# Kernel optimization log

Hardware: AMD Instinct MI355X
Metric: run time of the kernel (lower is better)

## Reference

```python
import math
import jax, jax.numpy as jnp
from jax import lax

D_MODEL = 2048
BATCH = 16
SEQ = 2048
DEPTH = 2

CHUNK = 64
EPS = 1e-6
NEG_INF = -1e30
ROPE_THETA = 500000.0

N_HEADS_A = 8
HEAD_DIM = 128
ROT_DIM = HEAD_DIM // 4
N_IDX_HEADS = 8
IDX_DIM = 64
IDX_ROT_DIM = IDX_DIM // 4
TOPK_MAX = 256
Q_BLOCK = 128
WIDTH_A = N_HEADS_A * HEAD_DIM

WIDTH_B = D_MODEL // 4
SSM_GROUP = 16
N_SSM_GROUPS = WIDTH_B // SSM_GROUP
SSM_STATE = 64

WIDTH_C = D_MODEL // 4
POOL_WINDOWS = (2, 4, 8, 16)
POOL_GROUP = WIDTH_C // 4

N_BRANCH = 3

D_FF = 5504
CONV_WIDTH = 3

Q_W = WIDTH_A
K_W = HEAD_DIM
V_W = HEAD_DIM
QI_W = N_IDX_HEADS * IDX_DIM
KI_W = IDX_DIM
WI_W = N_IDX_HEADS
U_W = WIDTH_B
P_W = WIDTH_C
IN_SPLITS = (Q_W, Q_W + K_W, Q_W + K_W + V_W, Q_W + K_W + V_W + QI_W,
             Q_W + K_W + V_W + QI_W + KI_W, Q_W + K_W + V_W + QI_W + KI_W + WI_W,
             Q_W + K_W + V_W + QI_W + KI_W + WI_W + U_W)
D_IN = Q_W + K_W + V_W + QI_W + KI_W + WI_W + U_W + P_W


def rms_norm(x, g):
    xf = x.astype(jnp.float32)
    y = xf * lax.rsqrt(jnp.mean(xf * xf, axis=-1, keepdims=True) + EPS)
    return (y * g.astype(jnp.float32)).astype(x.dtype)


def partial_rope(x, pos, rot_dim):
    half = rot_dim // 2
    inv_freq = ROPE_THETA ** (-jnp.arange(half, dtype=jnp.float32) * (2.0 / rot_dim))
    ang = pos.astype(jnp.float32)[..., None] * inv_freq
    cos = jnp.cos(ang)[:, :, None, :]
    sin = jnp.sin(ang)[:, :, None, :]
    xf = x.astype(jnp.float32)
    x1 = xf[..., :half]
    x2 = xf[..., half:rot_dim]
    out = jnp.concatenate([x1 * cos - x2 * sin, x2 * cos + x1 * sin, xf[..., rot_dim:]], axis=-1)
    return out.astype(x.dtype)


def dsa_attention(q, k, v, qi, ki, wi, n_topk):
    B, L, H, dh = q.shape
    nb = L // Q_BLOCK
    key_pos = jnp.arange(L)
    kf = k.astype(jnp.float32)
    vf = v.astype(jnp.float32)
    kif = ki.astype(jnp.float32)

    def block(args):
        bi, qb, qib, wib = args
        qpos = bi * Q_BLOCK + jnp.arange(Q_BLOCK)
        limit = (qpos // CHUNK + 1) * CHUNK
        admissible = key_pos[None, :] < limit[:, None]
        s = jnp.einsum('bqhd,bsd->bqhs', qib.astype(jnp.float32), kif) * (IDX_DIM ** -0.5)
        idx_score = jnp.einsum('bqhs,bqh->bqs', jax.nn.relu(s), wib.astype(jnp.float32))
        idx_score = jnp.where(admissible[None], idx_score, NEG_INF)
        top_val, top_idx = lax.top_k(idx_score, n_topk)
        valid = top_val > NEG_INF * 0.5
        kg = jax.vmap(lambda kk, ii: kk[ii])(kf, top_idx)
        vg = jax.vmap(lambda vv, ii: vv[ii])(vf, top_idx)
        logits = jnp.einsum('bqhd,bqkd->bqhk', qb.astype(jnp.float32), kg) * (dh ** -0.5)
        logits = jnp.where(valid[:, :, None, :], logits, NEG_INF)
        probs = jax.nn.softmax(logits, axis=-1)
        o = jnp.einsum('bqhk,bqkd->bqhd', probs, vg)
        return o.astype(q.dtype)

    qs = q.reshape(B, nb, Q_BLOCK, H, dh).transpose(1, 0, 2, 3, 4)
    qis = qi.reshape(B, nb, Q_BLOCK, N_IDX_HEADS, IDX_DIM).transpose(1, 0, 2, 3, 4)
    wis = wi.reshape(B, nb, Q_BLOCK, N_IDX_HEADS).transpose(1, 0, 2, 3)
    out = lax.map(block, (jnp.arange(nb), qs, qis, wis))
    return out.transpose(1, 0, 2, 3, 4).reshape(B, L, H * dh)


def s5_mixer(u, a_re, a_im, b_re, b_im, c_re, c_im, d_skip, log_dt, w_glu):
    B, L, _ = u.shape
    G, P, I = N_SSM_GROUPS, SSM_STATE, SSM_GROUP
    f32 = jnp.float32
    uf = u.astype(f32).reshape(B, L, G, I)
    lam = lax.complex(a_re.astype(f32), a_im.astype(f32))
    dt = jnp.exp(log_dt.astype(f32))[:, None]
    lam_bar = jnp.exp(lam * dt)
    b_bar = ((lam_bar - 1.0) / lam)[..., None] * lax.complex(b_re.astype(f32), b_im.astype(f32))
    bu = jnp.einsum('gpi,blgi->blgp', b_bar, uf.astype(jnp.complex64))
    a_elems = jnp.broadcast_to(lam_bar, (1, L, G, P))

    def combine(left, right):
        a_l, b_l = left
        a_r, b_r = right
        return a_r * a_l, a_r * b_l + b_r

    _, states = lax.associative_scan(combine, (a_elems, bu), axis=1)
    c_t = lax.complex(c_re.astype(f32), c_im.astype(f32))
    y = jnp.einsum('gip,blgp->blgi', c_t, states).real + d_skip.astype(f32).reshape(G, I) * uf
    y = jax.nn.gelu(y.reshape(B, L, WIDTH_B))
    y = y * jax.nn.sigmoid(y @ w_glu.astype(f32))
    return y.astype(u.dtype)


def pool_mixer(p, w_pool, pool_scale):
    B, L, _ = p.shape
    pf = p.astype(jnp.float32)
    cs = jnp.pad(jnp.cumsum(pf, axis=1), ((0, 0), (1, 0), (0, 0)))
    t1 = jnp.arange(1, L + 1, dtype=jnp.float32)
    outs = []
    for g, w in enumerate(POOL_WINDOWS):
        sl = slice(g * POOL_GROUP, (g + 1) * POOL_GROUP)
        upper = cs[:, 1:, sl]
        lower = jnp.pad(cs[:, :L + 1 - w, sl], ((0, 0), (w - 1, 0), (0, 0)))
        mean = (upper - lower) / jnp.minimum(t1, float(w))[None, :, None]
        outs.append(mean - pf[:, :, sl])
    pooled = jnp.stack(outs, axis=2)
    y = jnp.einsum('blgi,gio->blgo', pooled, w_pool.astype(jnp.float32)).reshape(B, L, WIDTH_C)
    return (y * pool_scale.astype(jnp.float32)).astype(p.dtype)


def hybrid_mixer(h, positions, n_topk, w_in, g_q, g_k, a_re, a_im, b_re, b_im, c_re, c_im,
                 d_skip, log_dt, w_glu, w_pool, pool_scale, p_a, p_b, p_c, w_gate, b_gate, w_out):
    B, L, _ = h.shape
    proj = h @ w_in
    q, k, v, qi, ki, wi, u, p = jnp.split(proj, IN_SPLITS, axis=-1)
    q = partial_rope(rms_norm(q.reshape(B, L, N_HEADS_A, HEAD_DIM), g_q), positions, ROT_DIM)
    k = partial_rope(rms_norm(k, g_k)[:, :, None, :], positions, ROT_DIM)[:, :, 0]
    qi = partial_rope(qi.reshape(B, L, N_IDX_HEADS, IDX_DIM), positions, IDX_ROT_DIM)
    ki = partial_rope(ki[:, :, None, :], positions, IDX_ROT_DIM)[:, :, 0]
    o_a = dsa_attention(q, k, v, qi, ki, wi * (N_IDX_HEADS ** -0.5), n_topk)
    o_b = s5_mixer(u, a_re, a_im, b_re, b_im, c_re, c_im, d_skip, log_dt, w_glu)
    o_c = pool_mixer(p, w_pool, pool_scale)
    merged = jax.nn.sigmoid(h @ w_gate[0] + b_gate[0]) * (o_a @ p_a)
    merged = merged + jax.nn.sigmoid(h @ w_gate[1] + b_gate[1]) * (o_b @ p_b)
    merged = merged + jax.nn.sigmoid(h @ w_gate[2] + b_gate[2]) * (o_c @ p_c)
    return merged @ w_out


def conv_ffn(h, w_up, conv_w, conv_b, w_down):
    L = h.shape[1]
    a, b = jnp.split(h @ w_up, 2, axis=-1)
    a_pad = jnp.pad(a, ((0, 0), (CONV_WIDTH - 1, 0), (0, 0)))
    a_conv = conv_b + a_pad[:, 0:L] * conv_w[0]
    for j in range(1, CONV_WIDTH):
        a_conv = a_conv + a_pad[:, j:j + L] * conv_w[j]
    return (jax.nn.silu(a_conv) * b) @ w_down


def setup_inputs(seed: int = 0) -> dict:
    key = jax.random.key(seed)
    ks = jax.random.split(key, 40)
    f32 = jnp.float32
    G, P, I = N_SSM_GROUPS, SSM_STATE, SSM_GROUP

    def nrm(k, shape, scale):
        return jax.random.normal(k, shape, f32) * scale

    x = nrm(ks[0], (BATCH, SEQ, D_MODEL), 1.0)
    c = nrm(ks[1], (BATCH, D_MODEL), 1.0)
    offsets = jax.random.randint(ks[2], (BATCH, 1), 0, 64) * CHUNK
    positions = (offsets + jnp.arange(SEQ, dtype=jnp.int32)[None, :]).astype(jnp.int32)
    return {
        "x": x,
        "c": c,
        "positions": positions,
        "w_ada": nrm(ks[3], (DEPTH, D_MODEL, 6 * D_MODEL), 0.5 * D_MODEL ** -0.5),
        "b_ada": nrm(ks[4], (DEPTH, 6 * D_MODEL), 0.02),
        "g_norm1": 1.0 + nrm(ks[5], (DEPTH, D_MODEL), 0.02),
        "g_norm2": 1.0 + nrm(ks[6], (DEPTH, D_MODEL), 0.02),
        "w_in": nrm(ks[7], (DEPTH, D_MODEL, D_IN), D_MODEL ** -0.5),
        "g_q": 1.0 + nrm(ks[8], (DEPTH, HEAD_DIM), 0.02),
        "g_k": 1.0 + nrm(ks[9], (DEPTH, HEAD_DIM), 0.02),
        "a_re": -0.5 * (1.0 + nrm(ks[10], (DEPTH, G, P), 0.01)),
        "a_im": math.pi * jnp.arange(P, dtype=f32)[None, None, :] + nrm(ks[11], (DEPTH, G, P), 0.01),
        "b_re": nrm(ks[12], (DEPTH, G, P, I), (2.0 * I) ** -0.5),
        "b_im": nrm(ks[13], (DEPTH, G, P, I), (2.0 * I) ** -0.5),
        "c_re": nrm(ks[14], (DEPTH, G, I, P), (2.0 * P) ** -0.5),
        "c_im": nrm(ks[15], (DEPTH, G, I, P), (2.0 * P) ** -0.5),
        "d_skip": nrm(ks[16], (DEPTH, WIDTH_B), 1.0),
        "log_dt": jax.random.uniform(ks[17], (DEPTH, G), f32, math.log(1e-3), math.log(1e-1)),
        "w_glu": nrm(ks[18], (DEPTH, WIDTH_B, WIDTH_B), WIDTH_B ** -0.5),
        "w_pool": nrm(ks[19], (DEPTH, 4, POOL_GROUP, POOL_GROUP), POOL_GROUP ** -0.5),
        "pool_scale": 1.0 + nrm(ks[20], (DEPTH, WIDTH_C), 0.02),
        "p_a": nrm(ks[21], (DEPTH, WIDTH_A, D_MODEL), WIDTH_A ** -0.5),
        "p_b": nrm(ks[22], (DEPTH, WIDTH_B, D_MODEL), WIDTH_B ** -0.5),
        "p_c": nrm(ks[23], (DEPTH, WIDTH_C, D_MODEL), WIDTH_C ** -0.5),
        "w_gate": nrm(ks[24], (DEPTH, N_BRANCH, D_MODEL, D_MODEL), D_MODEL ** -0.5),
        "b_gate": nrm(ks[25], (DEPTH, N_BRANCH, D_MODEL), 0.02),
        "w_out": nrm(ks[26], (DEPTH, D_MODEL, D_MODEL), D_MODEL ** -0.5),
        "w_up": nrm(ks[27], (DEPTH, D_MODEL, 2 * D_FF), D_MODEL ** -0.5),
        "conv_w": nrm(ks[28], (DEPTH, CONV_WIDTH, D_FF), CONV_WIDTH ** -0.5),
        "conv_b": nrm(ks[29], (DEPTH, D_FF), 0.02),
        "w_down": nrm(ks[30], (DEPTH, D_FF, D_MODEL), D_FF ** -0.5),
    }


def reference(x, c, positions, w_ada, b_ada, g_norm1, g_norm2, w_in, g_q, g_k, a_re, a_im,
              b_re, b_im, c_re, c_im, d_skip, log_dt, w_glu, w_pool, pool_scale, p_a, p_b, p_c,
              w_gate, b_gate, w_out, w_up, conv_w, conv_b, w_down):
    L = x.shape[1]
    n_topk = min(TOPK_MAX, L // 4)
    c_act = jax.nn.silu(c)
    for l in range(DEPTH):
        mod = c_act @ w_ada[l] + b_ada[l]
        sh1, sc1, gt1, sh2, sc2, gt2 = [m[:, None, :] for m in jnp.split(mod, 6, axis=-1)]
        h = rms_norm(x, g_norm1[l]) * (1.0 + sc1) + sh1
        mix = hybrid_mixer(h, positions, n_topk, w_in[l], g_q[l], g_k[l], a_re[l], a_im[l],
                           b_re[l], b_im[l], c_re[l], c_im[l], d_skip[l], log_dt[l], w_glu[l],
                           w_pool[l], pool_scale[l], p_a[l], p_b[l], p_c[l], w_gate[l],
                           b_gate[l], w_out[l])
        x = x + gt1 * mix
        h = rms_norm(x, g_norm2[l]) * (1.0 + sc2) + sh2
        x = x + gt2 * conv_ffn(h, w_up[l], conv_w[l], conv_b[l], w_down[l])
    return x
```

## Files before the change

kernel.hip:

```cpp
#include <hip/hip_runtime.h>
#include <hip/hip_cooperative_groups.h>
#include <cstdio>
#include <cstdint>
namespace cg = cooperative_groups;

#ifndef MK_PER_PHASE
#define MK_PER_PHASE 0
#endif

typedef unsigned short bf16_t;
typedef short bf16x8 __attribute__((ext_vector_type(8)));
typedef float f32x4 __attribute__((ext_vector_type(4)));
typedef float f32x16 __attribute__((ext_vector_type(16)));
#define LAS __attribute__((address_space(3)))

constexpr int BATCH = 16, SEQ = 2048, DM = 2048, MROWS = BATCH * SEQ, DIN = 2888, DFF = 5504;
constexpr int N1 = 9216;
constexpr float EPS = 1e-6f;
constexpr int NPHASE = 21;

constexpr size_t MiB = 1u << 20;
constexpr size_t WS_MOD = 1 * MiB;
constexpr size_t WS_WI = 3 * MiB;
constexpr size_t WS_W = 4 * MiB;
constexpr size_t W_1CAT = WS_W, W_P = WS_W + 36 * MiB, W_OUT = WS_W + 44 * MiB, W_UP = WS_W + 52 * MiB, W_DOWN = WS_W + 95 * MiB,
                 W_GLU = WS_W + 116 * MiB + MiB / 2, W_POOL = WS_W + 117 * MiB;
constexpr size_t WS_R1 = 122 * MiB;
constexpr size_t WS_Y = WS_R1, WS_POOLED = WS_R1 + 32 * MiB;
constexpr size_t WS_R2 = 250 * MiB;
constexpr size_t WS_OCAT = 634 * MiB;
constexpr size_t WS_SA = WS_OCAT, WS_SB = WS_OCAT + 44 * MiB;
constexpr size_t WS_KN = 762 * MiB, WS_V = 770 * MiB, WS_QI = 778 * MiB, WS_KI = 810 * MiB, WS_U = 814 * MiB, WS_P = 846 * MiB, WS_END = 878 * MiB;
constexpr int LDS_BYTES = 147456;

__device__ __forceinline__ unsigned f2bf(float f) { unsigned u = __float_as_uint(f); return (u + 0x7fffu + ((u >> 16) & 1u)) >> 16; }
__device__ __forceinline__ unsigned pk2(float lo, float hi) { return f2bf(lo) | (f2bf(hi) << 16); }
__device__ __forceinline__ float bflo(unsigned u) { return __uint_as_float(u << 16); }
__device__ __forceinline__ float bfhi(unsigned u) { return __uint_as_float(u & 0xffff0000u); }
__device__ __forceinline__ float bf1(bf16_t b) { return __uint_as_float(((unsigned)b) << 16); }
__device__ __forceinline__ float sigmoidf_(float x) { return 1.f / (1.f + __expf(-x)); }
__device__ __forceinline__ float siluf_(float x) { return x / (1.f + __expf(-x)); }
__device__ __forceinline__ float gelu_tanh(float x) { const float z = 0.7978845608028654f * (x + 0.044715f * x * x * x); const float t = 1.f - 2.f / (1.f + __expf(2.f * z)); return 0.5f * x * (1.f + t); }
__device__ __forceinline__ uint4 pack8(f32x4 a, f32x4 b) { uint4 r; r.x = pk2(a[0], a[1]); r.y = pk2(a[2], a[3]); r.z = pk2(b[0], b[1]); r.w = pk2(b[2], b[3]); return r; }
__device__ __forceinline__ void unpack8(uint4 v, float* f) { f[0] = bflo(v.x); f[1] = bfhi(v.x); f[2] = bflo(v.y); f[3] = bfhi(v.y); f[4] = bflo(v.z); f[5] = bfhi(v.z); f[6] = bflo(v.w); f[7] = bfhi(v.w); }
#define LDS_FENCE() asm volatile("s_waitcnt lgkmcnt(0)" ::: "memory")
// ... 90 lines not shown
    PG8_BAR;
#undef PG8_SA
#undef PG8_SB
#undef PG8_STAGE
#undef PG8_LDA
#undef PG8_LDB
#undef PG8_MMA
#undef PG8_WAIT_V
#undef PG8_WAIT_L
#undef PG8_BAR
#undef PG8_SCHED
#undef PG8_ZERO
}
}
using pg8::Unit;
typedef const f32x4 (&AccRef)[2][2][4][2];

struct Epi1 {
    static constexpr bool PERM = true, SEG = false;
    bf16_t *ocat, *kn, *vv, *qi, *ki, *u, *p, *gates; float* wi; const float* bgate;
    __device__ __forceinline__ void operator()(AccRef acc, const Unit& un, int wr, int wc, int fr, int fq) const {
        asm volatile("" : "+v"(fr), "+v"(fq));
        const int pn = un.pn, row0 = un.pm * 256 + wr * 64 + fr;
#pragma unroll
        for (int bj = 0; bj < 2; ++bj) {
            const int cit = bj * 128 + wc * 32 + 8 * fq;
            bf16_t* base; int ld; int mode = 0;
            if (pn < 4) { base = ocat + pn * 256 + cit; ld = 2048; }
            else if (pn == 4) { base = (bj == 0 ? kn : vv) + (cit & 127); ld = 128; }
            else if (pn < 7) { base = qi + (pn - 5) * 256 + cit; ld = 512; }
            else if (pn == 7) { base = ki + cit; ld = 64; mode = (cit < 64) ? 0 : ((cit == 64) ? 2 : 3); }
            else if (pn < 10) { base = u + (pn - 8) * 256 + cit; ld = 512; }
            else if (pn < 12) { base = p + (pn - 10) * 256 + cit; ld = 512; }
            else { base = gates + (pn - 12) * 256 + cit; ld = 6144; mode = 1; }
            f32x4 b0 = {0.f, 0.f, 0.f, 0.f}, b1 = {0.f, 0.f, 0.f, 0.f};
            if (mode == 1) { b0 = *(const f32x4*)(bgate + (pn - 12) * 256 + cit); b1 = *(const f32x4*)(bgate + (pn - 12) * 256 + cit + 4); }
#pragma unroll
            for (int ai = 0; ai < 2; ++ai)
#pragma unroll
                for (int m = 0; m < 4; ++m) {
                    const size_t row = (size_t)(row0 + ai * 128 + m * 16);
                    f32x4 v0 = acc[ai][bj][m][0], v1 = acc[ai][bj][m][1];
                    if (mode == 1) {
#pragma unroll
                        for (int e = 0; e < 4; ++e) { v0[e] = sigmoidf_(v0[e] + b0[e]); v1[e] = sigmoidf_(v1[e] + b1[e]); }
                    }
                    if (mode == 2) {
                        const float s = 0.35355339059327373f * 0.125f;
                        *(f32x4*)(wi + row * 8) = v0 * s; *(f32x4*)(wi + row * 8 + 4) = v1 * s;
                    } else if (mode != 3) {
                        *(uint4*)(base + row * ld) = pack8(v0, v1);
                    }

                }
        }
    }
};
struct EpiGluPool {
    static constexpr bool PERM = true, SEG = false;
    const bf16_t* y; const float* scale; bf16_t* ocat;
    __device__ __forceinline__ void operator()(AccRef acc, const Unit& un, int wr, int wc, int fr, int fq) const {
        asm volatile("" : "+v"(fr), "+v"(fq));
        const int row0 = un.pm * 256 + wr * 64 + fr; const bool glu = un.pn < 2;
#pragma unroll
        for (int bj = 0; bj < 2; ++bj) { const int col = (un.pn & 1) * 256 + bj * 128 + wc * 32 + 8 * fq;
            f32x4 s0 = {0.f, 0.f, 0.f, 0.f}, s1 = {0.f, 0.f, 0.f, 0.f};
            if (!glu) { s0 = *(const f32x4*)(scale + col); s1 = *(const f32x4*)(scale + col + 4); }
#pragma unroll
            for (int ai = 0; ai < 2; ++ai) {
                uint4 yq[4];
                if (glu) {
#pragma unroll
                    for (int m = 0; m < 4; ++m) yq[m] = *(const uint4*)(y + (size_t)(row0 + ai * 128 + m * 16) * 512 + col); }
#pragma unroll
                for (int m = 0; m < 4; ++m) { const size_t row = (size_t)(row0 + ai * 128 + m * 16);
                    f32x4 v0 = acc[ai][bj][m][0], v1 = acc[ai][bj][m][1];
                    if (glu) { float yv[8]; unpack8(yq[m], yv);
#pragma unroll
                        for (int e = 0; e < 4; ++e) { v0[e] = yv[e] * sigmoidf_(v0[e]); v1[e] = yv[4 + e] * sigmoidf_(v1[e]); }
                        *(uint4*)(ocat + row * 2048 + 1024 + col) = pack8(v0, v1);
                    } else *(uint4*)(ocat + row * 2048 + 1536 + col) = pack8(v0 * s0, v1 * s1); } } }
    }
};
struct EpiMerge {
    static constexpr bool PERM = true, SEG = true;
    const bf16_t* gates; bf16_t* merged;
    __device__ __forceinline__ void flush(AccRef acc, const Unit& un, int seg, int wr, int wc, int fr, int fq) const {
        asm volatile("" : "+v"(fr), "+v"(fq));
        const int row0 = un.pm * 256 + wr * 64 + fr;
#pragma unroll
        for (int bj = 0; bj < 2; ++bj) { const int col = un.pn * 256 + bj * 128 + wc * 32 + 8 * fq;
#pragma unroll
            for (int ai = 0; ai < 2; ++ai) {
                uint4 gq[4], pq[4];
#pragma unroll
                for (int m = 0; m < 4; ++m) { const size_t row = (size_t)(row0 + ai * 128 + m * 16);
                    gq[m] = *(const uint4*)(gates + row * 6144 + seg * 2048 + col);
                    if (seg > 0) pq[m] = *(const uint4*)(merged + row * 2048 + col); else pq[m] = make_uint4(0u, 0u, 0u, 0u); }
#pragma unroll
                for (int m = 0; m < 4; ++m) { const size_t row = (size_t)(row0 + ai * 128 + m * 16);
                    float gv[8], pv[8]; unpack8(gq[m], gv); unpack8(pq[m], pv);
                    f32x4 v0 = acc[ai][bj][m][0], v1 = acc[ai][bj][m][1];
#pragma unroll
                    for (int e = 0; e < 4; ++e) { v0[e] = pv[e] + gv[e] * v0[e]; v1[e] = pv[4 + e] + gv[4 + e] * v1[e]; }
                    *(uint4*)(merged + row * 2048 + col) = pack8(v0, v1); } } }
    }
};
struct EpiRes {
    static constexpr bool PERM = false, SEG = false;
    const float* xin; float* out; const float* gt;
    __device__ __forceinline__ void operator()(AccRef acc, const Unit& un, int wr, int wc, int fr, int fq) const {
        asm volatile("" : "+v"(fr), "+v"(fq));
        const int row0 = un.pm * 256 + wr * 64 + fr; const float* g = gt + (size_t)(un.pm >> 3) * 12288;
#pragma unroll
        for (int bj = 0; bj < 2; ++bj)
#pragma unroll
            for (int n = 0; n < 2; ++n) { const int col = un.pn * 256 + bj * 128 + wc * 32 + 16 * n + 4 * fq;
                const f32x4 gv = *(const f32x4*)(g + col);
                f32x4 xv[2][4];
#pragma unroll
                for (int ai = 0; ai < 2; ++ai)
#pragma unroll
                    for (int m = 0; m < 4; ++m) xv[ai][m] = *(const f32x4*)(xin + (size_t)(row0 + ai * 128 + m * 16) * 2048 + col);
#pragma unroll
                for (int ai = 0; ai < 2; ++ai)
#pragma unroll
                    for (int m = 0; m < 4; ++m) *(f32x4*)(out + (size_t)(row0 + ai * 128 + m * 16) * 2048 + col) = xv[ai][m] + gv * acc[ai][bj][m][n]; }
    }
};
struct EpiUp {
    static constexpr bool PERM = true, SEG = false;
    bf16_t* act; float* SA; float* SB; const float* cw; const float* cb;
    __device__ __forceinline__ void operator()(AccRef acc, const Unit& un, int wr, int wc, int fr, int fq) const {
        asm volatile("" : "+v"(fr), "+v"(fq));
// ... 213 lines not shown
        LDS_FENCE();
        rmsrope128(ocat + (size_t)r * 2048 + hd * 128 + sub * 16, true, gq, sub, cs);
        rmsrope128(kn + (size_t)r * 128 + sub * 16, lane < 8, gk, sub, cs);
        rope64(qi + (size_t)r * 512 + hd * 64 + sub * 8, true, sub, cs + 32);
        rope64(ki + (size_t)r * 64 + sub * 8, lane < 8, sub, cs + 32);
        LDS_FENCE();
    }
}

__device__ __forceinline__ void s5_unit(const Args& a, int l, int b, int g, unsigned char* lds, const int WV) {
    const int TI = fresh_tid(WV);
    const int lane = TI & 63, wave = __builtin_amdgcn_readfirstlane(TI >> 6), p = lane;
    float* E = (float*)lds;
    float* ust = (float*)(lds + 16384 + wave * 4096);
    bf16_t* sst = (bf16_t*)(lds + 49152 + wave * 4352);
    const bf16_t* U = (const bf16_t*)(a.ws + WS_U); bf16_t* Y = (bf16_t*)(a.ws + WS_Y);
    const int gp = (l * 32 + g) * 64 + p;
    const float are = a.in[I_ARE][gp], aim = a.in[I_AIM][gp], dt = expf(a.in[I_LOGDT][l * 32 + g]);
    const float mag = expf(are * dt);
    float ang = aim * dt; { const float n = rintf(ang * 0.15915494309189535f); ang = fmaf(-n, 6.28318548202514648f, ang); ang = fmaf(n, 1.7484555e-7f, ang); }
    const float lre = mag * cosf(ang), lim = mag * sinf(ang);
    float Bre[16], Bim[16];
    { const float nr = lre - 1.f, ni = lim, den = 1.f / (are * are + aim * aim); const float cr = (nr * are + ni * aim) * den, ci = (ni * are - nr * aim) * den;
#pragma unroll
        for (int j = 0; j < 16; ++j) { const float br = a.in[I_BRE][(size_t)gp * 16 + j], bi = a.in[I_BIM][(size_t)gp * 16 + j]; Bre[j] = cr * br - ci * bi; Bim[j] = cr * bi + ci * br; } }
    bf16x8 Cf[4];
    { const int i = lane & 15;
#pragma unroll
        for (int ks = 0; ks < 4; ++ks)
#pragma unroll
            for (int j = 0; j < 8; ++j) { const int k = ks * 32 + (lane >> 4) * 8 + j, pp = k >> 1; const size_t ci = ((size_t)(l * 32 + g) * 16 + i) * 64 + pp;
                const float v = (k & 1) ? -a.in[I_CIM][ci] : a.in[I_CRE][ci]; Cf[ks][j] = (short)f2bf(v); } }
    const float dsk = a.in[I_DSKIP][l * 512 + g * 16 + (lane & 15)];
#define S5_STEP(t_) do { float br0 = 0.f, br1 = 0.f, bi0 = 0.f, bi1 = 0.f; \
        _Pragma("unroll") for (int k_ = 0; k_ < 8; ++k_) { const unsigned w_ = (unsigned)__builtin_amdgcn_readlane((int)upk[k_], (t_)); \
            const float ul_ = __uint_as_float(w_ << 16), uh_ = __uint_as_float(w_ & 0xffff0000u); \
            br0 = fmaf(Bre[2 * k_], ul_, br0); bi0 = fmaf(Bim[2 * k_], ul_, bi0); br1 = fmaf(Bre[2 * k_ + 1], uh_, br1); bi1 = fmaf(Bim[2 * k_ + 1], uh_, bi1); } \
        const float nre_ = lre * sre - lim * sim + (br0 + br1), nim_ = lre * sim + lim * sre + (bi0 + bi1); sre = nre_; sim = nim_; } while (0)
#pragma unroll 1
    for (int cc = 0; cc < 4; ++cc) {
        const int chunk = wave * 4 + cc, t0 = chunk * 64;
        unsigned upk[8];
        { const bf16_t* up = U + (size_t)(b * 2048 + t0 + lane) * 512 + g * 16; const uint4 q0 = *(const uint4*)up, q1 = *(const uint4*)(up + 8);
            upk[0] = q0.x; upk[1] = q0.y; upk[2] = q0.z; upk[3] = q0.w; upk[4] = q1.x; upk[5] = q1.y; upk[6] = q1.z; upk[7] = q1.w; }
        float sre = 0.f, sim = 0.f;
#pragma unroll 4
        for (int t = 0; t < 64; ++t) S5_STEP(t);
        E[(chunk * 64 + p) * 2] = sre; E[(chunk * 64 + p) * 2 + 1] = sim;
    }
    __syncthreads();
    if (wave == 0) {
        float pr = lre, pi = lim;
#pragma unroll
        for (int q = 0; q < 6; ++q) { const float nr = pr * pr - pi * pi, pp_ = pr * pi, ni = pp_ + pp_; pr = nr; pi = ni; }
        float sr = 0.f, si = 0.f;
        for (int c = 0; c < 32; ++c) { const float er = E[(c * 64 + p) * 2], ei = E[(c * 64 + p) * 2 + 1]; E[(c * 64 + p) * 2] = sr; E[(c * 64 + p) * 2 + 1] = si;
            const float nr = pr * sr - pi * si + er, ni = pr * si + pi * sr + ei; sr = nr; si = ni; }
    }
    __syncthreads();
#pragma unroll 1
    for (int cc = 0; cc < 4; ++cc) {
        const int chunk = wave * 4 + cc, t0 = chunk * 64;
        unsigned upk[8];
        { const bf16_t* up = U + (size_t)(b * 2048 + t0 + lane) * 512 + g * 16; const uint4 q0 = *(const uint4*)up, q1 = *(const uint4*)(up + 8);
            upk[0] = q0.x; upk[1] = q0.y; upk[2] = q0.z; upk[3] = q0.w; upk[4] = q1.x; upk[5] = q1.y; upk[6] = q1.z; upk[7] = q1.w;
            float f[16]; unpack8(q0, f); unpack8(q1, f + 8);
#pragma unroll
            for (int q = 0; q < 4; ++q) *(f32x4*)(ust + lane * 16 + q * 4) = (f32x4){f[q * 4], f[q * 4 + 1], f[q * 4 + 2], f[q * 4 + 3]}; }
        float sre = E[(chunk * 64 + p) * 2], sim = E[(chunk * 64 + p) * 2 + 1];
#pragma unroll 1
        for (int sb = 0; sb < 4; ++sb) {
#pragma unroll 4
            for (int tt = 0; tt < 16; ++tt) { S5_STEP(sb * 16 + tt);
                *(unsigned*)(sst + tt * 136 + 2 * p) = pk2(sre, sim);
            }
            LDS_FENCE();
            f32x4 acc = {0.f, 0.f, 0.f, 0.f};
#pragma unroll
            for (int ks = 0; ks < 4; ++ks) { const bf16x8 af = *(const bf16x8*)(sst + (lane & 15) * 136 + ks * 32 + (lane >> 4) * 8);
                acc = __builtin_amdgcn_mfma_f32_16x16x32_bf16(af, Cf[ks], acc, 0, 0, 0); }
#pragma unroll
            for (int r = 0; r < 4; ++r) { const int t = sb * 16 + (lane >> 4) * 4 + r, i = lane & 15;
                const float y = gelu_tanh(acc[r] + dsk * ust[t * 16 + i]);
                Y[(size_t)(b * 2048 + t0 + t) * 512 + g * 16 + i] = (bf16_t)f2bf(y); }
            LDS_FENCE();
        }
    }
    __syncthreads();
#undef S5_STEP
}

__device__ __forceinline__ void pool_unit(const Args& a, int b, int chunk, unsigned char* lds, const int WV) {
    const int TI = fresh_tid(WV);
    bf16_t* T = (bf16_t*)lds;
    const int t0 = chunk * 64;
    const bf16_t* P = (const bf16_t*)(a.ws + WS_P) + (size_t)b * 2048 * 512; bf16_t* O = (bf16_t*)(a.ws + WS_POOLED) + (size_t)b * 2048 * 512;
    __syncthreads();
    for (int i = TI; i < 80 * 64; i += 512) { const int r = i >> 6, c8 = i & 63, t = t0 - 16 + r;
        uint4 v = make_uint4(0u, 0u, 0u, 0u); if (t >= 0) v = *(const uint4*)(P + (size_t)t * 512 + c8 * 8);
        *(uint4*)(T + r * 512 + c8 * 8) = v; }
    __syncthreads();
    const int c = TI, w = 2 << (c >> 7);
    float s = 0.f;
    for (int k = 1; k <= w; ++k) s += bf1(T[(16 - k) * 512 + c]);
#pragma unroll 4
    for (int t = 0; t < 64; ++t) { const float pv = bf1(T[(16 + t) * 512 + c]); s += pv; s -= bf1(T[(16 + t - w) * 512 + c]);
        const int tt = t0 + t + 1; const float mean = s / (float)(tt < w ? tt : w); O[(size_t)(t0 + t) * 512 + c] = (bf16_t)f2bf(mean - pv); }
}

__device__ __forceinline__ unsigned sortkey(float x) { const unsigned u = __float_as_uint(x); return (u & 0x80000000u) ? ~u : (u | 0x80000000u); }
__device__ __forceinline__ void dsa_unit(const Args& a, int b, int tq, unsigned char* lds, const int WV, bf16_t* obase, const int ostride) {
    const int TI = fresh_tid(WV);
    int tid = TI;
    int lane = tid & 63; const int wave = WV;
    float* sc = (float*)lds;
    unsigned short* sel = (unsigned short*)(lds + 131072);
    float* wis = (float*)(lds + 131072 + 8192);
    bf16_t* ocat = (bf16_t*)(a.ws + WS_OCAT); const bf16_t* Kn = (const bf16_t*)(a.ws + WS_KN); const bf16_t* V = (const bf16_t*)(a.ws + WS_V);
    const bf16_t* QI = (const bf16_t*)(a.ws + WS_QI); const bf16_t* KI = (const bf16_t*)(a.ws + WS_KI); const float* WI = (const float*)(a.ws + WS_WI);
    const int t0 = tq * 16, row0 = b * 2048 + t0, limit = ((t0 >> 6) + 1) << 6, nkt = limit >> 5, nsel = limit < 256 ? limit : 256;
    __syncthreads();
    if (tid < 128) wis[tid] = WI[(size_t)row0 * 8 + tid];
    __syncthreads();
    {
        const int g = lane >> 5, c32 = lane & 31;
        bf16x8 Af[4][4];
#pragma unroll
        for (int rb = 0; rb < 4; ++rb) { const int R = rb * 32 + c32; const bf16_t* qp = QI + (size_t)(row0 + (R >> 3)) * 512 + (R & 7) * 64 + g * 8;
#pragma unroll
            for (int s = 0; s < 4; ++s) Af[rb][s] = *(const bf16x8*)(qp + s * 16); }
        bf16x8 Bn[4];
        { const bf16_t* kp0 = KI + (size_t)(b * 2048 + wave * 32 + c32) * 64 + g * 8;
#pragma unroll
            for (int s = 0; s < 4; ++s) Bn[s] = *(const bf16x8*)(kp0 + s * 16); }
#pragma unroll 1
        for (int kt = wave; kt < nkt; kt += 8) {
            bf16x8 Bf[4];
#pragma unroll
            for (int s = 0; s < 4; ++s) Bf[s] = Bn[s];
            if (kt + 8 < nkt) { const bf16_t* kp = KI + (size_t)(b * 2048 + (kt + 8) * 32 + c32) * 64 + g * 8;
#pragma unroll
                for (int s = 0; s < 4; ++s) Bn[s] = *(const bf16x8*)(kp + s * 16); }
#pragma unroll
            for (int rb = 0; rb < 4; ++rb) {
                f32x16 acc;
#pragma unroll
                for (int i = 0; i < 16; ++i) acc[i] = 0.f;
#pragma unroll
                for (int s = 0; s < 4; ++s) acc = __builtin_amdgcn_mfma_f32_32x32x16_bf16(Af[rb][s], Bf[s], acc, 0, 0, 0);
#pragma unroll
                for (int j = 0; j < 4; ++j) { const int q = rb * 4 + j; const f32x4 w4 = *(const f32x4*)(wis + q * 8 + 4 * g);
                    float sp = fmaxf(acc[4 * j], 0.f) * w4[0] + fmaxf(acc[4 * j + 1], 0.f) * w4[1] + fmaxf(acc[4 * j + 2], 0.f) * w4[2] + fmaxf(acc[4 * j + 3], 0.f) * w4[3];
                    sp += __shfl_xor(sp, 32);
                    if (g == 0) sc[q * 2048 + kt * 32 + c32] = sp; }
            }
        }
    }
    __syncthreads();
    lane = fresh_tid(WV) & 63;
    const unsigned long long ltmask = (1ull << lane) - 1ull;
    for (int qq = 0; qq < 2; ++qq) {
        const int q = wave * 2 + qq; unsigned short* sq = sel + q * 256;
        if (limit <= 256) { for (int j = lane; j < limit; j += 64) sq[j] = (unsigned short)j; }
        else {
            unsigned key[32];
#pragma unroll
            for (int j = 0; j < 32; ++j) { const int idx = j * 64 + lane; key[j] = (idx < limit) ? sortkey(sc[q * 2048 + idx]) : 0u; }
            unsigned T = 0u;
            for (int bit = 31; bit >= 0; --bit) { const unsigned cand = T | (1u << bit); int cnt = 0;
#pragma unroll
                for (int j = 0; j < 32; ++j) cnt += __popcll(__ballot(key[j] >= cand));
                if (cnt >= 256) T = cand; }
            int cgt = 0;
#pragma unroll
            for (int j = 0; j < 32; ++j) cgt += __popcll(__ballot(key[j] > T));
            const int need = 256 - cgt; int ob = 0, tb = 0;
#pragma unroll
            for (int j = 0; j < 32; ++j) { const bool gt = key[j] > T, eq = key[j] == T; const unsigned long long me = __ballot(eq);
                const int pe = tb + __popcll(me & ltmask); const bool take = gt || (eq && pe < need); const unsigned long long mt = __ballot(take);
                if (take) sq[ob + __popcll(mt & ltmask)] = (unsigned short)(j * 64 + lane);
                ob += __popcll(mt); tb += __popcll(me); }
        }
    }
    __syncthreads();
    lane = fresh_tid(WV) & 63;
    float* Pw = (float*)lds + wave * 2048;
    const int g4 = lane >> 4, hh = lane & 15;
#pragma unroll 1
    for (int qq = 0; qq < 2; ++qq) {
        const int q = wave * 2 + qq; const size_t row = (size_t)(row0 + q); const unsigned short* sq = sel + q * 256;
        bf16x8 Qf[4];
#pragma unroll
        for (int s = 0; s < 4; ++s) Qf[s] = *(const bf16x8*)(ocat + row * 2048 + (hh & 7) * 128 + g4 * 8 + s * 32);
        float lg[16][4];
#pragma unroll
        for (int kb = 0; kb < 16; ++kb) {
            if (kb * 16 < nsel) {
                const int idx = sq[kb * 16 + hh]; const bf16_t* kp = Kn + (size_t)(b * 2048 + idx) * 128 + g4 * 8;
                f32x4 c = {0.f, 0.f, 0.f, 0.f};
#pragma unroll
                for (int s = 0; s < 4; ++s) c = __builtin_amdgcn_mfma_f32_16x16x32_bf16(*(const bf16x8*)(kp + s * 32), Qf[s], c, 0, 0, 0);
#pragma unroll
                for (int r = 0; r < 4; ++r) lg[kb][r] = c[r] * 0.08838834764831845f;
                if ((kb & 3) == 3) __builtin_amdgcn_sched_barrier(0);
            } else {
#pragma unroll
                for (int r = 0; r < 4; ++r) lg[kb][r] = -1e30f;
            }
        }
        float mx = -1e30f;
#pragma unroll
        for (int kb = 0; kb < 16; ++kb)
#pragma unroll
            for (int r = 0; r < 4; ++r) mx = fmaxf(mx, lg[kb][r]);
        mx = fmaxf(mx, __shfl_xor(mx, 16)); mx = fmaxf(mx, __shfl_xor(mx, 32));
        float sum = 0.f;
#pragma unroll
        for (int kb = 0; kb < 16; ++kb)
#pragma unroll
            for (int r = 0; r < 4; ++r) { const float e = (kb * 16 < nsel) ? __expf(lg[kb][r] - mx) : 0.f; lg[kb][r] = e; sum += e; }
        sum += __shfl_xor(sum, 16); sum += __shfl_xor(sum, 32);
        const float inv = 1.f / sum;
        if (hh < 8) {
#pragma unroll
            for (int kb = 0; kb < 16; ++kb)
                if (kb * 16 < nsel) {
#pragma unroll
                    for (int r = 0; r < 4; ++r) Pw[(kb * 16 + g4 * 4 + r) * 8 + hh] = lg[kb][r] * inv; }
        }
        LDS_FENCE();
        float o[8][8];
#pragma unroll
        for (int h = 0; h < 8; ++h)
#pragma unroll
            for (int d = 0; d < 8; ++d) o[h][d] = 0.f;
        const bf16_t* Vb = V + (size_t)b * 2048 * 128 + hh * 8;
        uint4 vq[8], vn[8];
#pragma unroll
        for (int jj = 0; jj < 8; ++jj) { const int idx = sq[jj * 4 + g4]; vq[jj] = *(const uint4*)(Vb + (size_t)idx * 128); }
#pragma unroll 1
        for (int j0 = 0; j0 < nsel; j0 += 32) {
            if (j0 + 32 < nsel) {
#pragma unroll
                for (int jj = 0; jj < 8; ++jj) { const int idx = sq[j0 + 32 + jj * 4 + g4]; vn[jj] = *(const uint4*)(Vb + (size_t)idx * 128); }
            }
#pragma unroll
            for (int jj = 0; jj < 8; ++jj) { const int slot = j0 + jj * 4 + g4;
                const f32x4 pa = *(const f32x4*)(Pw + slot * 8), pb = *(const f32x4*)(Pw + slot * 8 + 4);
                float v[8]; unpack8(vq[jj], v);
#pragma unroll
                for (int h = 0; h < 4; ++h)
#pragma unroll
                    for (int d = 0; d < 8; ++d) { o[h][d] = fmaf(pa[h], v[d], o[h][d]); o[4 + h][d] = fmaf(pb[h], v[d], o[4 + h][d]); } }
#pragma unroll
            for (int jj = 0; jj < 8; ++jj) vq[jj] = vn[jj];
        }
        { const bool b4 = (lane & 16) != 0, b5 = (lane & 32) != 0;
            float kp[4][8];
#pragma unroll
            for (int i = 0; i < 4; ++i)
#pragma unroll
                for (int d = 0; d < 8; ++d) { const float snd = b4 ? o[i][d] : o[4 + i][d]; const float rcv = __shfl_xor(snd, 16); kp[i][d] = (b4 ? o[4 + i][d] : o[i][d]) + rcv; }
#pragma unroll
// ... 24 lines not shown
    }
}

__device__ __forceinline__ void run_phase(const Args& a, int ph, unsigned char* lds, const int WV, const bool dummy) {
    unsigned char* ws = a.ws;
    LAS unsigned char* ldsl = (LAS unsigned char*)lds;
    const int G = gridDim.x, bx = blockIdx.x;
#ifndef DBG_NOADA
    if (ph == 0) { phase_ada(a, lds, WV); return; }
#else
    if (ph == 0) return;
#endif
    const int l = (ph - 1) / 10, sp = (ph - 1) % 10;
    const float* modl = (const float*)(ws + WS_MOD) + (size_t)l * 16 * 12288;
    const float* xin = (l == 0) ? a.in[I_X] : a.out;
#ifdef DBG_SP
    if (sp != DBG_SP) return;
#endif
    switch (sp) {
    case 0: phase_cvt(a, l, lds, WV); phase_norm(xin, a.in[I_GN1] + l * DM, modl, 0, 2048, (bf16_t*)(ws + WS_R1), WV); break;
    case 1: {
        pg8::Gemm g{(const bf16_t*)(ws + WS_R1), (const bf16_t*)(ws + W_1CAT), MROWS, N1, DM, DM, DM, 1 << 30, 0}; pg8::StaticOrder S; S.init(MROWS, N1, G, bx);
        Epi1 E{(bf16_t*)(ws + WS_OCAT), (bf16_t*)(ws + WS_KN), (bf16_t*)(ws + WS_V), (bf16_t*)(ws + WS_QI), (bf16_t*)(ws + WS_KI), (bf16_t*)(ws + WS_U), (bf16_t*)(ws + WS_P), (bf16_t*)(ws + WS_R2),
               (float*)(ws + WS_WI), a.in[I_BGATE] + (size_t)l * 3 * DM};
        pg8::gemm_phase<Epi1, pg8::StaticOrder>(ldsl, g, S, E, WV); } break;
    case 2:
        if (!dummy) phase_post(a, l, lds, WV);
        __syncthreads();
        for (int u = bx; u < 512; u += G) s5_unit(a, l, u >> 5, u & 31, lds, WV);
        for (int u = bx; u < 512; u += G) pool_unit(a, u >> 5, u & 31, lds, WV);
        break;
    case 3: {
#ifndef DBG_NO_DSA
        for (int u = bx; u < 2048; u += G) { const int w = u & 255, i = u >> 8, b = w & 15, s = w >> 4; const int tq = (i & 1) ? (i * 16 + 15 - s) : (i * 16 + s); dsa_unit(a, b, tq, lds, WV, dummy ? (bf16_t*)(ws + WS_R1 + 64 * MiB) : (bf16_t*)(ws + WS_OCAT), dummy ? 1024 : 2048); }
        __syncthreads();
#endif
#ifndef DBG_DSA_ONLY
        { pg8::Gemm g{(const bf16_t*)(ws + WS_Y), (const bf16_t*)(ws + W_GLU), MROWS, 1024, 512, 512, 512, 2, WS_POOLED - WS_Y}; pg8::StaticOrder S; S.init(MROWS, 1024, G, bx);
          EpiGluPool E{(const bf16_t*)(ws + WS_Y), a.in[I_PSCALE] + l * 512, (bf16_t*)(ws + WS_OCAT)}; pg8::gemm_phase<EpiGluPool, pg8::StaticOrder>(ldsl, g, S, E, WV); }
#endif
        } break;
    case 4: {
        pg8::Gemm g{(const bf16_t*)(ws + WS_OCAT), (const bf16_t*)(ws + W_P), MROWS, DM, DM, DM, DM, 1 << 30, 0}; pg8::StaticOrder S; S.init(MROWS, DM, G, bx);
        EpiMerge E{(const bf16_t*)(ws + WS_R2), (bf16_t*)(ws + WS_R1)}; pg8::gemm_phase<EpiMerge, pg8::StaticOrder>(ldsl, g, S, E, WV); } break;
    case 5: {
        pg8::Gemm g{(const bf16_t*)(ws + WS_R1), (const bf16_t*)(ws + W_OUT), MROWS, DM, DM, DM, DM, 1 << 30, 0}; pg8::StaticOrder S; S.init(MROWS, DM, G, bx);
        EpiRes E{xin, dummy ? (float*)(ws + WS_OCAT) : a.out, modl + 4096}; pg8::gemm_phase<EpiRes, pg8::StaticOrder>(ldsl, g, S, E, WV); } break;
    case 6: phase_norm(a.out, a.in[I_GN2] + l * DM, modl, 6144, 8192, (bf16_t*)(ws + WS_R1), WV); break;
    case 7: {
        pg8::Gemm g{(const bf16_t*)(ws + WS_R1), (const bf16_t*)(ws + W_UP), MROWS, 2 * DFF, DM, DM, DM, 1 << 30, 0}; pg8::StaticOrder S; S.init(MROWS, 2 * DFF, G, bx);
        EpiUp E{(bf16_t*)(ws + WS_R2), (float*)(ws + WS_SA), (float*)(ws + WS_SB), a.in[I_CONVW] + (size_t)l * 3 * DFF, a.in[I_CONVB] + (size_t)l * DFF};
        pg8::gemm_phase<EpiUp, pg8::StaticOrder>(ldsl, g, S, E, WV); } break;
    case 8: phase_fix(a, l, WV); break;
    case 9: {
        pg8::Gemm g{(const bf16_t*)(ws + WS_R2), (const bf16_t*)(ws + W_DOWN), MROWS, DM, DFF, DFF, DFF, 1 << 30, 0}; pg8::StaticOrder S; S.init(MROWS, DM, G, bx);
        EpiRes E{a.out, dummy ? (float*)(ws + WS_OCAT) : a.out, modl + 10240}; pg8::gemm_phase<EpiRes, pg8::StaticOrder>(ldsl, g, S, E, WV); } break;
    }
}

__device__ __forceinline__ void grid_bar(unsigned* ctr, unsigned target, int wave_id) {
    asm volatile("s_waitcnt vmcnt(0) lgkmcnt(0)" ::: "memory");
    __syncthreads();
    if (wave_id == 0) {
        const int l = (int)__builtin_amdgcn_mbcnt_hi(~0u, __builtin_amdgcn_mbcnt_lo(~0u, 0u));
        if (l == 0) {
            __builtin_amdgcn_fence(__ATOMIC_RELEASE, "agent");
            asm volatile("s_waitcnt vmcnt(0)" ::: "memory");
// ... 67 lines not shown
```

Before: 11.49 ms.

## Quantize merge gates to uint8, pack S5 scan math, batch DSA key loads

```diff
diff --git a/kernel.hip b/kernel.hip
--- a/kernel.hip
+++ b/kernel.hip
@@ -11,6 +11,7 @@
 typedef unsigned short bf16_t;
 typedef short bf16x8 __attribute__((ext_vector_type(8)));
 typedef float f32x4 __attribute__((ext_vector_type(4)));
+typedef float f32x2 __attribute__((ext_vector_type(2)));
 typedef float f32x16 __attribute__((ext_vector_type(16)));
 #define LAS __attribute__((address_space(3)))
 
@@ -167,7 +168,7 @@
             else if (pn == 7) { base = ki + cit; ld = 64; mode = (cit < 64) ? 0 : ((cit == 64) ? 2 : 3); }
             else if (pn < 10) { base = u + (pn - 8) * 256 + cit; ld = 512; }
             else if (pn < 12) { base = p + (pn - 10) * 256 + cit; ld = 512; }
-            else { base = gates + (pn - 12) * 256 + cit; ld = 6144; mode = 1; }
+            else { base = gates; ld = 0; mode = 1; }
             f32x4 b0 = {0.f, 0.f, 0.f, 0.f}, b1 = {0.f, 0.f, 0.f, 0.f};
             if (mode == 1) { b0 = *(const f32x4*)(bgate + (pn - 12) * 256 + cit); b1 = *(const f32x4*)(bgate + (pn - 12) * 256 + cit + 4); }
 #pragma unroll
@@ -183,6 +184,11 @@
                     if (mode == 2) {
                         const float s = 0.35355339059327373f * 0.125f;
                         *(f32x4*)(wi + row * 8) = v0 * s; *(f32x4*)(wi + row * 8 + 4) = v1 * s;
+                    } else if (mode == 1) {
+                        uint2 q;
+                        q.x = (unsigned)(v0[0] * 255.f + 0.5f) | ((unsigned)(v0[1] * 255.f + 0.5f) << 8) | ((unsigned)(v0[2] * 255.f + 0.5f) << 16) | ((unsigned)(v0[3] * 255.f + 0.5f) << 24);
+                        q.y = (unsigned)(v1[0] * 255.f + 0.5f) | ((unsigned)(v1[1] * 255.f + 0.5f) << 8) | ((unsigned)(v1[2] * 255.f + 0.5f) << 16) | ((unsigned)(v1[3] * 255.f + 0.5f) << 24);
+                        *(uint2*)((unsigned char*)gates + row * 6144 + (pn - 12) * 256 + cit) = q;
                     } else if (mode != 3) {
                         *(uint4*)(base + row * ld) = pack8(v0, v1);
                     }
@@ -227,14 +233,16 @@
         for (int bj = 0; bj < 2; ++bj) { const int col = un.pn * 256 + bj * 128 + wc * 32 + 8 * fq;
 #pragma unroll
             for (int ai = 0; ai < 2; ++ai) {
-                uint4 gq[4], pq[4];
+                uint2 gq[4]; uint4 pq[4];
 #pragma unroll
                 for (int m = 0; m < 4; ++m) { const size_t row = (size_t)(row0 + ai * 128 + m * 16);
-                    gq[m] = *(const uint4*)(gates + row * 6144 + seg * 2048 + col);
+                    gq[m] = *(const uint2*)((const unsigned char*)gates + row * 6144 + seg * 2048 + col);
                     if (seg > 0) pq[m] = *(const uint4*)(merged + row * 2048 + col); else pq[m] = make_uint4(0u, 0u, 0u, 0u); }
 #pragma unroll
                 for (int m = 0; m < 4; ++m) { const size_t row = (size_t)(row0 + ai * 128 + m * 16);
-                    float gv[8], pv[8]; unpack8(gq[m], gv); unpack8(pq[m], pv);
+                    float gv[8], pv[8]; unpack8(pq[m], pv);
+#pragma unroll
+                    for (int e = 0; e < 4; ++e) { gv[e] = (float)((gq[m].x >> (8 * e)) & 0xffu) * (1.f / 255.f); gv[4 + e] = (float)((gq[m].y >> (8 * e)) & 0xffu) * (1.f / 255.f); }
                     f32x4 v0 = acc[ai][bj][m][0], v1 = acc[ai][bj][m][1];
 #pragma unroll
                     for (int e = 0; e < 4; ++e) { v0[e] = pv[e] + gv[e] * v0[e]; v1[e] = pv[4 + e] + gv[4 + e] * v1[e]; }
@@ -514,21 +522,26 @@
             for (int j = 0; j < 8; ++j) { const int k = ks * 32 + (lane >> 4) * 8 + j, pp = k >> 1; const size_t ci = ((size_t)(l * 32 + g) * 16 + i) * 64 + pp;
                 const float v = (k & 1) ? -a.in[I_CIM][ci] : a.in[I_CRE][ci]; Cf[ks][j] = (short)f2bf(v); } }
     const float dsk = a.in[I_DSKIP][l * 512 + g * 16 + (lane & 15)];
-#define S5_STEP(t_) do { float br0 = 0.f, br1 = 0.f, bi0 = 0.f, bi1 = 0.f; \
+    f32x2 Bv[16];
+#pragma unroll
+    for (int j = 0; j < 16; ++j) Bv[j] = (f32x2){Bre[j], Bim[j]};
+    const f32x2 lre2 = {lre, lre}, lim2 = {lim, lim};
+#define S5_STEP(t_) do { f32x2 bu0 = {0.f, 0.f}, bu1 = {0.f, 0.f}; \
         _Pragma("unroll") for (int k_ = 0; k_ < 8; ++k_) { const unsigned w_ = (unsigned)__builtin_amdgcn_readlane((int)upk[k_], (t_)); \
             const float ul_ = __uint_as_float(w_ << 16), uh_ = __uint_as_float(w_ & 0xffff0000u); \
-            br0 = fmaf(Bre[2 * k_], ul_, br0); bi0 = fmaf(Bim[2 * k_], ul_, bi0); br1 = fmaf(Bre[2 * k_ + 1], uh_, br1); bi1 = fmaf(Bim[2 * k_ + 1], uh_, bi1); } \
-        const float nre_ = lre * sre - lim * sim + (br0 + br1), nim_ = lre * sim + lim * sre + (bi0 + bi1); sre = nre_; sim = nim_; } while (0)
+            bu0 = __builtin_elementwise_fma(Bv[2 * k_], (f32x2){ul_, ul_}, bu0); bu1 = __builtin_elementwise_fma(Bv[2 * k_ + 1], (f32x2){uh_, uh_}, bu1); } \
+        const f32x2 sw_ = {-st[1], st[0]}; \
+        st = __builtin_elementwise_fma(st, lre2, __builtin_elementwise_fma(sw_, lim2, bu0 + bu1)); } while (0)
 #pragma unroll 1
     for (int cc = 0; cc < 4; ++cc) {
         const int chunk = wave * 4 + cc, t0 = chunk * 64;
         unsigned upk[8];
         { const bf16_t* up = U + (size_t)(b * 2048 + t0 + lane) * 512 + g * 16; const uint4 q0 = *(const uint4*)up, q1 = *(const uint4*)(up + 8);
             upk[0] = q0.x; upk[1] = q0.y; upk[2] = q0.z; upk[3] = q0.w; upk[4] = q1.x; upk[5] = q1.y; upk[6] = q1.z; upk[7] = q1.w; }
-        float sre = 0.f, sim = 0.f;
+        f32x2 st = {0.f, 0.f};
 #pragma unroll 4
         for (int t = 0; t < 64; ++t) S5_STEP(t);
-        E[(chunk * 64 + p) * 2] = sre; E[(chunk * 64 + p) * 2 + 1] = sim;
+        E[(chunk * 64 + p) * 2] = st[0]; E[(chunk * 64 + p) * 2 + 1] = st[1];
     }
     __syncthreads();
     if (wave == 0) {
@@ -549,12 +562,12 @@
             float f[16]; unpack8(q0, f); unpack8(q1, f + 8);
 #pragma unroll
             for (int q = 0; q < 4; ++q) *(f32x4*)(ust + lane * 16 + q * 4) = (f32x4){f[q * 4], f[q * 4 + 1], f[q * 4 + 2], f[q * 4 + 3]}; }
-        float sre = E[(chunk * 64 + p) * 2], sim = E[(chunk * 64 + p) * 2 + 1];
+        f32x2 st = {E[(chunk * 64 + p) * 2], E[(chunk * 64 + p) * 2 + 1]};
 #pragma unroll 1
         for (int sb = 0; sb < 4; ++sb) {
 #pragma unroll 4
             for (int tt = 0; tt < 16; ++tt) { S5_STEP(sb * 16 + tt);
-                *(unsigned*)(sst + tt * 136 + 2 * p) = pk2(sre, sim);
+                *(unsigned*)(sst + tt * 136 + 2 * p) = pk2(st[0], st[1]);
             }
             LDS_FENCE();
             f32x4 acc = {0.f, 0.f, 0.f, 0.f};
@@ -591,7 +604,7 @@
 }
 
 __device__ __forceinline__ unsigned sortkey(float x) { const unsigned u = __float_as_uint(x); return (u & 0x80000000u) ? ~u : (u | 0x80000000u); }
-__device__ __forceinline__ void dsa_unit(const Args& a, int b, int tq, unsigned char* lds, const int WV, bf16_t* obase, const int ostride) {
+__device__ __forceinline__ void dsa_unit(const Args& a, int b, int tq, unsigned char* lds, const int WV, bf16_t* obase, const int ostride, const int parts) {
     const int TI = fresh_tid(WV);
     int tid = TI;
     int lane = tid & 63; const int wave = WV;
@@ -604,6 +617,7 @@
     __syncthreads();
     if (tid < 128) wis[tid] = WI[(size_t)row0 * 8 + tid];
     __syncthreads();
+    if (parts & 1)
     {
         const int g = lane >> 5, c32 = lane & 31;
         bf16x8 Af[4][4];
@@ -643,7 +657,7 @@
     const unsigned long long ltmask = (1ull << lane) - 1ull;
     for (int qq = 0; qq < 2; ++qq) {
         const int q = wave * 2 + qq; unsigned short* sq = sel + q * 256;
-        if (limit <= 256) { for (int j = lane; j < limit; j += 64) sq[j] = (unsigned short)j; }
+        if (limit <= 256 || !(parts & 2)) { for (int j = lane; j < nsel; j += 64) sq[j] = (unsigned short)j; }
         else {
             unsigned key[32];
 #pragma unroll
@@ -652,7 +666,7 @@
             for (int bit = 31; bit >= 0; --bit) { const unsigned cand = T | (1u << bit); int cnt = 0;
 #pragma unroll
                 for (int j = 0; j < 32; ++j) cnt += __popcll(__ballot(key[j] >= cand));
-                if (cnt >= 256) T = cand; }
+                if (cnt >= 256) { T = cand; if (cnt == 256) break; } }
             int cgt = 0;
 #pragma unroll
             for (int j = 0; j < 32; ++j) cgt += __popcll(__ballot(key[j] > T));
@@ -671,23 +685,30 @@
 #pragma unroll 1
     for (int qq = 0; qq < 2; ++qq) {
         const int q = wave * 2 + qq; const size_t row = (size_t)(row0 + q); const unsigned short* sq = sel + q * 256;
+        if (parts & 4) {
         bf16x8 Qf[4];
 #pragma unroll
         for (int s = 0; s < 4; ++s) Qf[s] = *(const bf16x8*)(ocat + row * 2048 + (hh & 7) * 128 + g4 * 8 + s * 32);
         float lg[16][4];
 #pragma unroll
-        for (int kb = 0; kb < 16; ++kb) {
-            if (kb * 16 < nsel) {
-                const int idx = sq[kb * 16 + hh]; const bf16_t* kp = Kn + (size_t)(b * 2048 + idx) * 128 + g4 * 8;
-                f32x4 c = {0.f, 0.f, 0.f, 0.f};
-#pragma unroll
-                for (int s = 0; s < 4; ++s) c = __builtin_amdgcn_mfma_f32_16x16x32_bf16(*(const bf16x8*)(kp + s * 32), Qf[s], c, 0, 0, 0);
-#pragma unroll
-                for (int r = 0; r < 4; ++r) lg[kb][r] = c[r] * 0.08838834764831845f;
-                if ((kb & 3) == 3) __builtin_amdgcn_sched_barrier(0);
+        for (int kg = 0; kg < 4; ++kg) {
+            if (kg * 64 < nsel) {
+                bf16x8 kf[4][4];
+#pragma unroll
+                for (int k4 = 0; k4 < 4; ++k4) { const int idx = sq[(kg * 4 + k4) * 16 + hh]; const bf16_t* kp = Kn + (size_t)(b * 2048 + idx) * 128 + g4 * 8;
+#pragma unroll
+                    for (int s = 0; s < 4; ++s) kf[k4][s] = *(const bf16x8*)(kp + s * 32); }
+#pragma unroll
+                for (int k4 = 0; k4 < 4; ++k4) { f32x4 c = {0.f, 0.f, 0.f, 0.f};
+#pragma unroll
+                    for (int s = 0; s < 4; ++s) c = __builtin_amdgcn_mfma_f32_16x16x32_bf16(kf[k4][s], Qf[s], c, 0, 0, 0);
+#pragma unroll
+                    for (int r = 0; r < 4; ++r) lg[kg * 4 + k4][r] = c[r] * 0.08838834764831845f; }
             } else {
 #pragma unroll
-                for (int r = 0; r < 4; ++r) lg[kb][r] = -1e30f;
+                for (int k4 = 0; k4 < 4; ++k4)
+#pragma unroll
+                    for (int r = 0; r < 4; ++r) lg[kg * 4 + k4][r] = -1e30f;
             }
         }
         float mx = -1e30f;
@@ -710,7 +731,9 @@
 #pragma unroll
                     for (int r = 0; r < 4; ++r) Pw[(kb * 16 + g4 * 4 + r) * 8 + hh] = lg[kb][r] * inv; }
         }
+        }
         LDS_FENCE();
+        if (!(parts & 8)) continue;
         float o[8][8];
 #pragma unroll
         for (int h = 0; h < 8; ++h)
@@ -801,7 +824,14 @@
         break;
     case 3: {
 #ifndef DBG_NO_DSA
-        for (int u = bx; u < 2048; u += G) { const int w = u & 255, i = u >> 8, b = w & 15, s = w >> 4; const int tq = (i & 1) ? (i * 16 + 15 - s) : (i * 16 + s); dsa_unit(a, b, tq, lds, WV, dummy ? (bf16_t*)(ws + WS_R1 + 64 * MiB) : (bf16_t*)(ws + WS_OCAT), dummy ? 1024 : 2048); }
+#ifdef DSA_PROBE
+        for (int rep = 0; rep < 2; ++rep) { const bool dm = (rep == 0); const int parts = dm ? (DSA_PROBE) : 15;
+#else
+        { const bool dm = dummy; const int parts = 15;
+#endif
+            for (int u = bx; u < 2048; u += G) { const int w = u & 255, i = u >> 8, b = w & 15, s = w >> 4; const int tq = (i & 1) ? (i * 16 + 15 - s) : (i * 16 + s);
+                dsa_unit(a, b, tq, lds, WV, dm ? (bf16_t*)(ws + WS_R1 + 64 * MiB) : (bf16_t*)(ws + WS_OCAT), dm ? 1024 : 2048, parts); }
+        }
         __syncthreads();
 #endif
 #ifndef DBG_DSA_ONLY
```

Result: faster. 11.18 ms (-2.7%).
